# Kernel optimization log

Hardware: AMD Instinct MI355X
Metric: run time of the kernel (lower is better)

The kernel has to match this reference:

```python
"""Hybrid YOCO-style decoder trunk: HGRN2 gated linear recurrence layer(s) followed by
dilated sliding-window attention layer(s) that all read one shared K/V; every layer also
cross-attends into a fixed set of memory tokens, and every layer has a SwiGLU channel mixer.

Inputs:  x   (BATCH, SEQ, D_MODEL) float32, residual stream
         mem (BATCH, 256, D_MODEL) float32, memory tokens
Output:  (BATCH, SEQ, D_MODEL) residual stream after DEPTH layers.
"""
import jax, jax.numpy as jnp
from jax import lax

D_MODEL = 1024
BATCH = 8
SEQ = 4096
DEPTH = 2

N_A_LAYERS = DEPTH // 2
N_B_LAYERS = DEPTH - N_A_LAYERS

HEAD_DIM = 128
A_HEADS = 6
A_WIDTH = A_HEADS * HEAD_DIM
CHUNK = 64

B_HEADS = 6
B_WIDTH = B_HEADS * HEAD_DIM
DILATED_GROUPS = ((128, 1), (512, 4), (2048, 16))
N_GROUPS = len(DILATED_GROUPS)
ROPE_THETA = 10000.0

MEM_TOKENS = 256
MEM_HEADS = 4
MEM_HEAD_DIM = 64
MEM_WIDTH = MEM_HEADS * MEM_HEAD_DIM

MIX_WIDTH = A_WIDTH + MEM_WIDTH
A_COLS = 4 * A_WIDTH + MEM_WIDTH
B_COLS = N_GROUPS * B_WIDTH + MEM_WIDTH
FFN_HIDDEN = ((-(-8 * D_MODEL // 3)) + 255) // 256 * 256
EPS = 1e-6


def rms_norm(x, g):
    xf = x.astype(jnp.float32)
    y = xf * lax.rsqrt(jnp.mean(xf * xf, axis=-1, keepdims=True) + EPS)
    return (y * g.astype(jnp.float32)).astype(x.dtype)


def rope(x, pos):
    dh = x.shape[-1]
    half = dh // 2
    inv = ROPE_THETA ** (-jnp.arange(half, dtype=jnp.float32) / half)
    ang = pos.astype(jnp.float32)[:, None] * inv[None, :]
    cos = jnp.cos(ang)[None, :, None, :]
    sin = jnp.sin(ang)[None, :, None, :]
    xf = x.astype(jnp.float32)
    x1, x2 = xf[..., :half], xf[..., half:]
    out = jnp.concatenate([x1 * cos - x2 * sin, x2 * cos + x1 * sin], axis=-1)
    return out.astype(x.dtype)


def hgrn2_chunkwise(q, f_logit, i, lb):
    """HGRN2: f = lb + (1-lb) sigmoid(.), S_t = diag(f_t) S_{t-1} + (1-f_t) i_t^T, o_t = S_t^T q_t.
    q, f_logit, i: (B, S, H, dk); lb: (H, dk). Returns (B, S, H, dv) float32."""
    Bn, S, H, dk = q.shape
    nC = S // CHUNK
    f = lb + (1.0 - lb) * jax.nn.sigmoid(f_logit.astype(jnp.float32))
    k = 1.0 - f
    logf = jnp.log(f)
    qf = jax.nn.silu(q.astype(jnp.float32))
    vf = i.astype(jnp.float32)

    def chunks(t):
        return t.reshape(Bn, nC, CHUNK, H, t.shape[-1]).transpose(1, 0, 3, 2, 4)

    qc, kc, vc, gc = chunks(qf), chunks(k), chunks(vf), chunks(logf)
    b = jnp.cumsum(gc, axis=3)
    b_end = b[:, :, :, -1:, :]
    q_in = qc * jnp.exp(b)
    k_in = kc * jnp.exp(-b)
    k_out = kc * jnp.exp(b_end - b)
    causal = jnp.tril(jnp.ones((CHUNK, CHUNK), dtype=bool))
    att = jnp.where(causal, jnp.einsum('nbhqd,nbhkd->nbhqk', q_in, k_in), 0.0)
    o_intra = jnp.einsum('nbhqk,nbhke->nbhqe', att, vc)
    decay = jnp.exp(b_end[:, :, :, 0, :])

    def step(state, xs):
        q_n, k_n, v_n, dec = xs
        o_n = jnp.einsum('bhqd,bhde->bhqe', q_n, state)
        state = dec[..., None] * state + jnp.einsum('bhkd,bhke->bhde', k_n, v_n)
        return state, o_n

    s0 = jnp.zeros((Bn, H, dk, vf.shape[-1]), jnp.float32)
    _, o_inter = lax.scan(step, s0, (q_in, k_out, vc, decay))
    o = o_intra + o_inter
    return o.transpose(1, 0, 3, 2, 4).reshape(Bn, S, H, vf.shape[-1])


def dilated_branch(q, k, v, window, dilation):
    """Causal dilated sliding window: query t attends t - j*dilation, j = 0..window/dilation.
    Keys are gathered by stride (residue classes mod dilation), then a banded block
    attention (own block + previous block) runs on each residue subsequence.
    q, k, v: (B, S, H, dh). Returns o (B,S,H,dh) and log-sum-exp (B,S,H) float32."""
    Bn, S, H, dh = q.shape
    span = window // dilation
    blk = span
    L = S // dilation
    nb = -(-L // blk)
    Lp = nb * blk

    def by_residue(t):
        t = t.reshape(Bn, L, dilation, H, dh).transpose(0, 2, 3, 1, 4)
        return jnp.pad(t, ((0, 0), (0, 0), (0, 0), (0, Lp - L), (0, 0)))

    def band(t):
        tp = jnp.pad(t, ((0, 0), (0, 0), (0, 0), (blk, 0), (0, 0)))
        prev = tp[:, :, :, :Lp].reshape(Bn, dilation, H, nb, blk, dh)
        cur = tp[:, :, :, blk:].reshape(Bn, dilation, H, nb, blk, dh)
        return jnp.concatenate([prev, cur], axis=4)

    qb = by_residue(q).reshape(Bn, dilation, H, nb, blk, dh)
    kb = band(by_residue(k))
    vb = band(by_residue(v))
    s = jnp.einsum('brhnqd,brhnkd->brhnqk', qb, kb,
                   preferred_element_type=jnp.float32) * (dh ** -0.5)
    qpos = jnp.arange(nb)[:, None, None] * blk + jnp.arange(blk)[None, :, None]
    kpos = (jnp.arange(nb)[:, None, None] - 1) * blk + jnp.arange(2 * blk)[None, None, :]
    dist = qpos - kpos
    mask = (dist >= 0) & (dist <= span) & (kpos >= 0)
    s = jnp.where(mask, s, -jnp.inf)
    lse = jax.nn.logsumexp(s, axis=-1)
    p = jnp.exp(s - lse[..., None])
    o = jnp.einsum('brhnqk,brhnkd->brhnqd', p.astype(v.dtype), vb)
    o = o.reshape(Bn, dilation, H, Lp, dh)[:, :, :, :L].transpose(0, 3, 1, 2, 4).reshape(Bn, S, H, dh)
    lse = lse.reshape(Bn, dilation, H, Lp)[..., :L].transpose(0, 3, 1, 2).reshape(Bn, S, H)
    return o, lse


def memory_attention(q, mk, mv):
    s = jnp.einsum('bshd,bmhd->bhsm', q, mk,
                   preferred_element_type=jnp.float32) * (q.shape[-1] ** -0.5)
    p = jax.nn.softmax(s, axis=-1)
    return jnp.einsum('bhsm,bmhd->bshd', p.astype(mv.dtype), mv)


def setup_inputs(seed: int = 0) -> dict:
    key = jax.random.key(seed)
    ks = jax.random.split(key, 24)

    def w(k, shape, fan_in):
        return jax.random.normal(k, shape, jnp.float32) * (fan_in ** -0.5)

    def gain(k, shape):
        return 1.0 + 0.02 * jax.random.normal(k, shape, jnp.float32)

    return {
        "x": jax.random.normal(ks[0], (BATCH, SEQ, D_MODEL), jnp.float32),
        "mem": jax.random.normal(ks[1], (BATCH, MEM_TOKENS, D_MODEL), jnp.float32),
        "norm_mix": gain(ks[2], (DEPTH, D_MODEL)),
        "norm_ffn": gain(ks[3], (DEPTH, D_MODEL)),
        "a_w_in": w(ks[4], (N_A_LAYERS, D_MODEL, A_COLS), D_MODEL),
        "a_lb_logits": 0.1 * jax.random.normal(ks[5], (N_A_LAYERS + 1, A_WIDTH), jnp.float32),
        "a_onorm": gain(ks[6], (N_A_LAYERS, A_WIDTH)),
        "b_w_in": w(ks[7], (N_B_LAYERS, D_MODEL, B_COLS), D_MODEL),
        "b_qnorm": gain(ks[8], (N_B_LAYERS, N_GROUPS, HEAD_DIM)),
        "kv_norm": gain(ks[9], (D_MODEL,)),
        "w_kv": w(ks[10], (D_MODEL, 2 * B_WIDTH), D_MODEL),
        "b_knorm": gain(ks[11], (HEAD_DIM,)),
        "mem_norm": gain(ks[12], (DEPTH, D_MODEL)),
        "w_mem_kv": w(ks[13], (DEPTH, D_MODEL, 2 * MEM_WIDTH), D_MODEL),
        "mem_qnorm": gain(ks[14], (DEPTH, MEM_HEAD_DIM)),
        "mem_knorm": gain(ks[15], (DEPTH, MEM_HEAD_DIM)),
        "w_out": w(ks[16], (DEPTH, MIX_WIDTH, D_MODEL), MIX_WIDTH),
        "w_gate_up": w(ks[17], (DEPTH, D_MODEL, 2 * FFN_HIDDEN), D_MODEL),
        "w_down": w(ks[18], (DEPTH, FFN_HIDDEN, D_MODEL), FFN_HIDDEN),
    }


def reference(x, mem, norm_mix, norm_ffn, a_w_in, a_lb_logits, a_onorm, b_w_in, b_qnorm,
              kv_norm, w_kv, b_knorm, mem_norm, w_mem_kv, mem_qnorm, mem_knorm,
              w_out, w_gate_up, w_down):
    Bn, S, _ = x.shape
    pos = jnp.arange(S)
    lb_all = jnp.cumsum(jax.nn.softmax(a_lb_logits.astype(jnp.float32), axis=0), axis=0)
    h = x
    k_sh = None
    v_sh = None
    for l in range(DEPTH):
        xn = rms_norm(h, norm_mix[l])
        mn = rms_norm(mem, mem_norm[l])
        mk, mv = jnp.split(mn @ w_mem_kv[l], 2, axis=-1)
        mk = rms_norm(mk.reshape(Bn, MEM_TOKENS, MEM_HEADS, MEM_HEAD_DIM), mem_knorm[l])
        mv = mv.reshape(Bn, MEM_TOKENS, MEM_HEADS, MEM_HEAD_DIM)
        if l < N_A_LAYERS:
            proj = xn @ a_w_in[l]
            q, f, i, g, mq = jnp.split(proj, [A_WIDTH, 2 * A_WIDTH, 3 * A_WIDTH, 4 * A_WIDTH], axis=-1)
            shp = (Bn, S, A_HEADS, HEAD_DIM)
            o = hgrn2_chunkwise(q.reshape(shp), f.reshape(shp), i.reshape(shp),
                                lb_all[l].reshape(A_HEADS, HEAD_DIM))
            o = rms_norm(o, a_onorm[l].reshape(A_HEADS, HEAD_DIM)) * jax.nn.silu(g.reshape(shp).astype(jnp.float32))
            mix_main = o.reshape(Bn, S, A_WIDTH).astype(h.dtype)
        else:
            j = l - N_A_LAYERS
            proj = xn @ b_w_in[j]
            qs = proj[..., :N_GROUPS * B_WIDTH].reshape(Bn, S, N_GROUPS, B_HEADS, HEAD_DIM)
            mq = proj[..., N_GROUPS * B_WIDTH:]
            outs = []
            lses = []
            for gi, (win, dil) in enumerate(DILATED_GROUPS):
                qg = rope(rms_norm(qs[:, :, gi], b_qnorm[j, gi]), pos)
                o_g, lse_g = dilated_branch(qg, k_sh, v_sh, win, dil)
                outs.append(o_g)
                lses.append(lse_g)
            alpha = jax.nn.softmax(jnp.stack(lses, axis=0), axis=0)
            o = jnp.sum(alpha[..., None] * jnp.stack(outs, axis=0).astype(jnp.float32), axis=0)
            mix_main = o.reshape(Bn, S, B_WIDTH).astype(h.dtype)
        mq = rms_norm(mq.reshape(Bn, S, MEM_HEADS, MEM_HEAD_DIM), mem_qnorm[l])
        mo = memory_attention(mq, mk, mv).reshape(Bn, S, MEM_WIDTH)
        h = h + jnp.concatenate([mix_main, mo.astype(h.dtype)], axis=-1) @ w_out[l]
        gt, up = jnp.split(rms_norm(h, norm_ffn[l]) @ w_gate_up[l], 2, axis=-1)
        h = h + (jax.nn.silu(gt) * up) @ w_down[l]
        if l == N_A_LAYERS - 1:
            k_sh, v_sh = jnp.split(rms_norm(h, kv_norm) @ w_kv, 2, axis=-1)
            k_sh = rope(rms_norm(k_sh.reshape(Bn, S, B_HEADS, HEAD_DIM), b_knorm), pos)
            v_sh = v_sh.reshape(Bn, S, B_HEADS, HEAD_DIM)
    return h
```

## Files before the change

### kernel.hip

```cpp
#include <hip/hip_runtime.h>
#include <stdint.h>

typedef unsigned short bf16_t;
typedef short bf16x8 __attribute__((ext_vector_type(8)));
typedef float f32x4 __attribute__((ext_vector_type(4)));
typedef unsigned u32x4 __attribute__((ext_vector_type(4)));
typedef unsigned u32x2 __attribute__((ext_vector_type(2)));

constexpr int DM = 1024, BATCH = 8, SEQ = 4096, T = BATCH * SEQ;
constexpr int HD = 128, NH = 6, AW = 768;
constexpr int MEMT = 256, MH = 4, MHD = 64, MW = 256, MROWS = BATCH * MEMT;
constexpr int A_COLS = 4 * AW + MW;
constexpr int B_COLS = 3 * AW + MW;
constexpr int KVB_COLS = 2 * AW + B_COLS;
constexpr int FFN = 2816;
constexpr float EPS = 1e-6f;
constexpr float LOG2E = 1.4426950408889634f;

constexpr size_t MiB = 1u << 20;
constexpr size_t WS_WA    = 0;
constexpr size_t WS_WKVB  = WS_WA + 7 * MiB;
constexpr size_t WS_WO    = WS_WKVB + 8 * MiB;
constexpr size_t WS_WGU   = WS_WO + 4 * MiB;
constexpr size_t WS_WD    = WS_WGU + 22 * MiB;
constexpr size_t WS_WMKV  = WS_WD + 11 * MiB;
constexpr size_t WS_SMALL = WS_WMKV + 2 * MiB;
constexpr size_t SM_LB = 0, SM_COS = 4096, SM_SIN = SM_COS + 4096 * 64 * 4, SM_SS0 = SM_SIN + 4096 * 64 * 4,
                 SM_SS1 = SM_SS0 + T * 4, SM_SS2 = SM_SS1 + T * 4, SM_SS3 = SM_SS2 + T * 4, SM_SSM = SM_SS3 + T * 4, SM_END = SM_SSM + MROWS * 4;
static_assert(SM_END <= 4 * MiB, "small");
constexpr size_t WS_XB    = WS_SMALL + 4 * MiB;
constexpr size_t WS_MEMB  = WS_XB + 64 * MiB;
constexpr size_t WS_MK    = WS_MEMB + 4 * MiB;
constexpr size_t WS_MV    = WS_MK + 2 * MiB;
constexpr size_t WS_R1    = WS_MV + 2 * MiB;
constexpr size_t WS_QS    = WS_R1;
constexpr size_t WS_VV    = WS_QS + 48 * MiB;
constexpr size_t WS_SG    = WS_VV + 48 * MiB;
constexpr size_t WS_MQ0   = WS_SG + 48 * MiB;
constexpr size_t WS_LF    = WS_MQ0 + 16 * MiB;
constexpr size_t WS_MIX   = WS_R1 + 256 * MiB;
constexpr size_t WS_TMP   = WS_MIX + 64 * MiB;
constexpr size_t WS_ACT   = WS_R1;
constexpr size_t WS_TMP2  = WS_ACT + 176 * MiB;
constexpr size_t WS_KR    = WS_R1;
constexpr size_t WS_VS    = WS_KR + 48 * MiB;
constexpr size_t WS_QG    = WS_VS + 48 * MiB;
constexpr size_t WS_MQ1   = WS_QG + 144 * MiB;
constexpr size_t WS_LSE   = WS_TMP;
constexpr size_t WS_END   = 512 * MiB;

__device__ __forceinline__ float bf2f(bf16_t v) { return __uint_as_float((unsigned)v << 16); }
__device__ __forceinline__ bf16_t f2bf(float f) { unsigned u = __float_as_uint(f); return (bf16_t)((u + 0x7fffu + ((u >> 16) & 1u)) >> 16); }
__device__ __forceinline__ float silu_f(float v) { return v / (1.f + __expf(-v)); }
__device__ __forceinline__ float wave_sum(float v) {
#pragma unroll
    for (int o = 1; o < 64; o <<= 1) v += __shfl_xor(v, o);
    return v;
}
__device__ __forceinline__ float wave_max(float v) {
#pragma unroll
    for (int o = 1; o < 64; o <<= 1) v = fmaxf(v, __shfl_xor(v, o));
    return v;
}

namespace nv {
__global__ void wt_kernel(const float* __restrict__ W, const float* __restrict__ gain, bf16_t* __restrict__ out, int K, int N, int row_off) {
    __shared__ float tile[32][33];
    const int n0 = blockIdx.x * 32, k0 = blockIdx.y * 32;
    const int tx = threadIdx.x & 31, ty = threadIdx.x >> 5;
    for (int i = ty; i < 32; i += 8) tile[i][tx] = W[(size_t)(k0 + i) * N + n0 + tx] * (gain ? gain[k0 + i] : 1.f);
    __syncthreads();
    for (int i = ty; i < 32; i += 8) out[(size_t)(row_off + n0 + i) * K + k0 + tx] = f2bf(tile[tx][i]);
}
__global__ void rows_kernel(const float* __restrict__ x, bf16_t* __restrict__ xb, float* __restrict__ ss, int rows) {
    const int row = blockIdx.x * 4 + (threadIdx.x >> 6), lane = threadIdx.x & 63;
    if (row >= rows) return;
    const f32x4* xr = (const f32x4*)(x + (size_t)row * DM) + lane;
    float s = 0.f;
#pragma unroll
    for (int j = 0; j < 4; ++j) { f32x4 v = xr[64 * j]; s += v.x * v.x + v.y * v.y + v.z * v.z + v.w * v.w;
        u32x2 o; o.x = f2bf(v.x) | ((unsigned)f2bf(v.y) << 16); o.y = f2bf(v.z) | ((unsigned)f2bf(v.w) << 16);
        *((u32x2*)(xb + (size_t)row * DM) + lane + 64 * j) = o; }
    s = wave_sum(s);
    if (lane == 0) ss[row] = s;
}
__global__ void misc_kernel(const float* __restrict__ lb_logits, float* __restrict__ sm) {
    const int i = blockIdx.x * blockDim.x + threadIdx.x;
    if (i < AW) { const float a0 = lb_logits[i], a1 = lb_logits[AW + i]; const float m = fmaxf(a0, a1); const float e0 = expf(a0 - m), e1 = expf(a1 - m); sm[SM_LB / 4 + i] = e0 / (e0 + e1); }
    if (i < 4096 * 64) { const int pos = i >> 6, fi = i & 63; const float inv = powf(10000.f, -(float)fi / 64.f); const float ang = (float)pos * inv;
        sm[SM_COS / 4 + i] = cosf(ang); sm[SM_SIN / 4 + i] = sinf(ang); }
    if (i < T) { sm[SM_SS1 / 4 + i] = 0.f; sm[SM_SS2 / 4 + i] = 0.f; sm[SM_SS3 / 4 + i] = 0.f; }
}
__global__ __launch_bounds__(256) void gemm_kernel(const bf16_t* __restrict__ A, const bf16_t* __restrict__ Bt, float* __restrict__ C, int K, int ldc) {
    const int wave = threadIdx.x >> 6, lane = threadIdx.x & 63, r = lane & 15, g = lane >> 4;
    const int m0 = blockIdx.y * 128 + (wave >> 1) * 64, n0 = blockIdx.x * 128 + (wave & 1) * 64;
    f32x4 acc[4][4];
#pragma unroll
    for (int i = 0; i < 4; ++i)
#pragma unroll
        for (int j = 0; j < 4; ++j) acc[i][j] = (f32x4){0.f, 0.f, 0.f, 0.f};
    for (int k0 = 0; k0 < K; k0 += 32) {
        bf16x8 a[4], b[4];
#pragma unroll
        for (int i = 0; i < 4; ++i) a[i] = *(const bf16x8*)(A + (size_t)(m0 + 16 * i + r) * K + k0 + 8 * g);
#pragma unroll
        for (int j = 0; j < 4; ++j) b[j] = *(const bf16x8*)(Bt + (size_t)(n0 + 16 * j + r) * K + k0 + 8 * g);
#pragma unroll
        for (int i = 0; i < 4; ++i)
#pragma unroll
            for (int j = 0; j < 4; ++j) acc[i][j] = __builtin_amdgcn_mfma_f32_16x16x32_bf16(a[i], b[j], acc[i][j], 0, 0, 0);
    }
#pragma unroll
// ... 79 lines not shown
__global__ __launch_bounds__(256) void hgrn_kernel(const bf16_t* __restrict__ QS, const float* __restrict__ LF, const bf16_t* __restrict__ VV, const bf16_t* __restrict__ SG,
                                                   const float* __restrict__ onorm, bf16_t* MIX) {
    __shared__ float qs[128], kk[128], ff[128], vv[128], part[256], red[2];
    const int b = blockIdx.x / NH, h = blockIdx.x % NH, tid = threadIdx.x, dv = tid & 127, half = tid >> 7;
    float S[64];
#pragma unroll
    for (int i = 0; i < 64; ++i) S[i] = 0.f;
    for (int t = 0; t < SEQ; ++t) {
        const size_t off = (size_t)(b * SEQ + t) * AW + h * 128;
        if (tid < 128) { const float f = __expf(LF[off + tid]); ff[tid] = f; kk[tid] = 1.f - f; qs[tid] = bf2f(QS[off + tid]); vv[tid] = bf2f(VV[off + tid]); }
        __syncthreads();
        const float v = vv[dv]; float o = 0.f;
#pragma unroll
        for (int i = 0; i < 64; ++i) { const int dk = half * 64 + i; S[i] = ff[dk] * S[i] + kk[dk] * v; o += S[i] * qs[dk]; }
        part[tid] = o;
        __syncthreads();
        if (tid < 128) { o = part[tid] + part[tid + 128]; const float s2 = wave_sum(o * o); if ((tid & 63) == 0) red[tid >> 6] = s2; part[tid] = o; }
        __syncthreads();
        if (tid < 128) { const float r2 = rsqrtf((red[0] + red[1]) * (1.f / 128.f) + EPS);
            MIX[(size_t)(b * SEQ + t) * DM + h * 128 + tid] = f2bf(part[tid] * r2 * onorm[h * 128 + tid] * bf2f(SG[off + tid])); }
    }
}
__global__ __launch_bounds__(256) void memattn_kernel(const bf16_t* __restrict__ MQ, const bf16_t* __restrict__ MK, const bf16_t* __restrict__ MV, bf16_t* MIX) {
    __shared__ float qsh[4][64];
    const int w = threadIdx.x >> 6, lane = threadIdx.x & 63;
    const int item = blockIdx.x * 4 + w, row = item >> 2, hd = item & 3, b = row / SEQ;
    qsh[w][lane] = bf2f(MQ[(size_t)row * MW + hd * 64 + lane]);
    __syncthreads();
    float s[4], m = -1e30f;
#pragma unroll
    for (int j = 0; j < 4; ++j) { const bf16_t* kr = MK + ((size_t)(b * MEMT + lane + 64 * j)) * MW + hd * 64; float a = 0.f;
        for (int c8 = 0; c8 < 8; ++c8) { const bf16x8 kv = *(const bf16x8*)(kr + 8 * c8);
#pragma unroll
            for (int e = 0; e < 8; ++e) a += qsh[w][c8 * 8 + e] * bf2f((bf16_t)kv[e]); }
        s[j] = a; m = fmaxf(m, a); }
    m = wave_max(m);
    float l = 0.f;
#pragma unroll
    for (int j = 0; j < 4; ++j) { s[j] = exp2f(s[j] - m); l += s[j]; }
    l = wave_sum(l);
    float o = 0.f;
#pragma unroll
    for (int j = 0; j < 4; ++j)
        for (int kq = 0; kq < 64; ++kq) { const float p = __shfl(s[j], kq); o += p * bf2f(MV[((size_t)(b * MEMT + kq + 64 * j)) * MW + hd * 64 + lane]); }
    MIX[(size_t)row * DM + AW + hd * 64 + lane] = f2bf(o / l);
}
__global__ __launch_bounds__(256) void dilattn_kernel(const bf16_t* __restrict__ QG, const bf16_t* __restrict__ KR, const bf16_t* __restrict__ VS, bf16_t* MIX) {
    __shared__ float qsh[4][3][128];
    const int w = threadIdx.x >> 6, lane = threadIdx.x & 63;
    const int item = blockIdx.x * 4 + w, row = item / NH, h = item % NH, b = row / SEQ, t = row % SEQ;
#pragma unroll
    for (int g = 0; g < 3; ++g) { qsh[w][g][lane] = bf2f(QG[((size_t)g * T + row) * AW + h * 128 + lane]); qsh[w][g][64 + lane] = bf2f(QG[((size_t)g * T + row) * AW + h * 128 + 64 + lane]); }
    __syncthreads();
    float s[3][3]; float m = -1e30f;
#pragma unroll
    for (int g = 0; g < 3; ++g) { const int dil = g == 0 ? 1 : (g == 1 ? 4 : 16);
#pragma unroll
        for (int jj = 0; jj < 3; ++jj) { const int j = lane + 64 * jj; const int pk = t - j * dil; float a = -1e30f;
            if (j <= 128 && pk >= 0) { const bf16_t* kr = KR + ((size_t)(b * SEQ + pk)) * AW + h * 128; a = 0.f; for (int c8 = 0; c8 < 16; ++c8) { const bf16x8 kv = *(const bf16x8*)(kr + 8 * c8);
#pragma unroll
                for (int e = 0; e < 8; ++e) a += qsh[w][g][c8 * 8 + e] * bf2f((bf16_t)kv[e]); } }
            s[g][jj] = a; m = fmaxf(m, a); } }
    m = wave_max(m);
    float l = 0.f;
#pragma unroll
    for (int g = 0; g < 3; ++g)
#pragma unroll
        for (int jj = 0; jj < 3; ++jj) { const float p = s[g][jj] > -1e29f ? exp2f(s[g][jj] - m) : 0.f; s[g][jj] = p; l += p; }
    l = wave_sum(l);
    float o0 = 0.f, o1 = 0.f;
#pragma unroll
    for (int g = 0; g < 3; ++g) { const int dil = g == 0 ? 1 : (g == 1 ? 4 : 16);
#pragma unroll
        for (int jj = 0; jj < 3; ++jj) {
            const int nk = jj < 2 ? 64 : 1;
            for (int kq = 0; kq < nk; ++kq) { const int j = kq + 64 * jj; const int pk = t - j * dil; if (pk < 0) break;
                const float p = __shfl(s[g][jj], kq);
                const bf16_t* vr = VS + ((size_t)(b * SEQ + pk)) * AW + h * 128;
                o0 += p * bf2f(vr[lane]); o1 += p * bf2f(vr[64 + lane]); } } }
    MIX[(size_t)row * DM + h * 128 + lane] = f2bf(o0 / l); MIX[(size_t)row * DM + h * 128 + 64 + lane] = f2bf(o1 / l);
}
}

#include <hip/hip_cooperative_groups.h>
namespace cg = cooperative_groups;
#define LAS __attribute__((address_space(3)))
#define GAS __attribute__((address_space(1)))

constexpr int NTHREADS = 512, NWAVES = 8;
constexpr int RING_BYTES = 131072;
constexpr int XSCR_OFF = RING_BYTES;
constexpr int LDS_BYTES = 147456;

__host__ __device__ __forceinline__ int rho_of(int r) { return 16 * ((r >> 2) & 1) + 4 * (r >> 3) + (r & 3); }
__host__ __device__ __forceinline__ int slot_std(int c) { return (c & ~31) + rho_of(c & 31); }
__host__ __device__ __forceinline__ int slot_rope(int d) { return 32 * ((d & 63) >> 4) + 16 * (d >> 6) + (d & 15); }
__host__ __device__ __forceinline__ int slot_mq(int c) { return 128 * ((c >> 5) & 1) + 32 * (c >> 6) + rho_of(c & 31); }
enum { MAP_WA = 0, MAP_KV = 1, MAP_BIN = 2, MAP_STD = 3, MAP_GU = 4, MAP_MKV0 = 5, MAP_MKV1 = 6 };
__device__ __forceinline__ int dst_row(int map, int n) {
    switch (map) {
    case MAP_WA:  return n < 3072 ? (n & ~127) + slot_std(n & 127) : 3072 + slot_mq(n - 3072);
    case MAP_KV:  return n < 768 ? (n & ~127) + slot_rope(n & 127) : (n & ~127) + slot_std(n & 127);
    case MAP_BIN: return n < 2304 ? 1536 + (n & ~127) + slot_rope(n & 127) : 3840 + slot_mq(n - 2304);
    case MAP_STD: return (n & ~127) + slot_std(n & 127);
    case MAP_GU:  return n < FFN ? 256 * (n >> 7) + slot_std(n & 127) : 256 * ((n - FFN) >> 7) + 128 + slot_std((n - FFN) & 127);
    case MAP_MKV0: return n < 256 ? slot_mq(n) : 256 + ((n - 256) & ~127) + slot_std((n - 256) & 127);
    default:       return 512 + (n < 256 ? slot_mq(n) : 256 + ((n - 256) & ~127) + slot_std((n - 256) & 127));
    }
}

typedef float f32x2_t __attribute__((ext_vector_type(2))); typedef __bf16 bf16x2_t __attribute__((ext_vector_type(2)));
__device__ __forceinline__ unsigned cvt_pk_bf16(float lo, float hi) { f32x2_t v = {lo, hi}; bf16x2_t b = __builtin_convertvector(v, bf16x2_t); return __builtin_bit_cast(unsigned, b); }
__device__ __forceinline__ float fast_sigmoid(float v) { return __builtin_amdgcn_rcpf(1.f + __builtin_amdgcn_exp2f(-LOG2E * v)); }
__device__ __forceinline__ float fast_silu(float v) { return v * fast_sigmoid(v); }

namespace pg8 {
constexpr int BM = 256, BK = 64, HALF = 128, HTB = HALF * BK * 2, STAGE_BYTES = 8 * HTB, NXCD = 8, WGM = 8;
__host__ __device__ __forceinline__ int lds_byte(int r, int c) { const int st = (r >> 4) * 2 + (c >> 5), rr = r & 15, cc = c & 31, ob = rr * 64 + cc * 2; return st * 1024 + (ob ^ (((ob >> 9) & 1) << 5)); }
__host__ __device__ __forceinline__ void stage_rc(int b, int& R, int& C) { const int st = b / 1024, sb = b % 1024, swz = sb ^ (((sb >> 9) & 1) << 5); R = (st >> 1) * 16 + swz / 64; C = (st & 1) * 32 + (swz % 64) / 2; }
struct Unit { int pm, pn; };
struct StaticOrder {
    int nM, nN, nwg, G, c;
    __device__ void init(int M, int N, int G_, int c_) { nM = M / BM; nN = N / BM; nwg = nM * nN; G = G_; c = c_; }
    __device__ bool next(int i, Unit& u) const {
        const long L = (long)i * G + c; if (L >= nwg) return false;
        int wgid = (int)L; { const int q = nwg / NXCD, r = nwg % NXCD, xcd = wgid % NXCD, off = wgid / NXCD; wgid = (xcd < r ? xcd * (q + 1) : r * (q + 1) + (xcd - r) * q) + off; }
        const int nig = WGM * nN, gid = wgid / nig, fm = gid * WGM, gsz = (nM - fm) < WGM ? (nM - fm) : WGM;
        u.pm = fm + ((wgid % nig) % gsz); u.pn = (wgid % nig) / gsz; return true;
    }
};
typedef f32x4 Acc[2][2][4][2];

template <class Epi>
__device__ __forceinline__ void gemm_phase(LAS unsigned char* lds, const bf16_t* A, const bf16_t* Bt, int M, int N, int K, const StaticOrder& S, const Epi& E) {
    int tid = threadIdx.x; asm volatile("" : "+v"(tid));
    const int wid = __builtin_amdgcn_readfirstlane(tid >> 6), lane = tid & 63, wr = wid >> 2, wc = wid & 3, fr = lane & 15, fq = lane >> 4;
    const int nt = K / BK;
    unsigned voff[2];
#pragma unroll
    for (int i = 0; i < 2; ++i) { int R, C; stage_rc(tid * 16 + i * 8192, R, C); voff[i] = (unsigned)(R * K + C) * 2u; }
    const size_t kstep = (size_t)(BK * 2);
    const size_t hstep = (size_t)HALF * K * 2;
    const size_t tstep = 2 * hstep;
    const unsigned ldsw = (unsigned)wid * 1024u;
    const int aoff = lds_byte(wr * 64 + fr, fq * 8), boff = lds_byte(wc * 32 + fr, fq * 8);
#define PG8_SA(b, h) (((b) * 2 + (h)) * HTB)
#define PG8_SB(b, h) ((4 + (b) * 2 + (h)) * HTB)
#define PG8_STAGE(bufoff, gbase) do { _Pragma("unroll") for (int _i = 0; _i < 2; ++_i) \
        __builtin_amdgcn_global_load_lds((const unsigned*)((const char*)(gbase) + voff[_i]), (LAS unsigned*)(lds + (bufoff) + ldsw + _i * 8192), 16, 0, 0); } while (0)
#define PG8_LDA(dst, b, h) do { _Pragma("unroll") for (int m = 0; m < 4; ++m) _Pragma("unroll") for (int k = 0; k < 2; ++k) dst[m][k] = *(const LAS bf16x8*)(lds + PG8_SA(b, h) + aoff + m * 2048 + k * 1024); } while (0)
#define PG8_LDB(dst, b, h) do { _Pragma("unroll") for (int n = 0; n < 2; ++n) _Pragma("unroll") for (int k = 0; k < 2; ++k) dst[n][k] = *(const LAS bf16x8*)(lds + PG8_SB(b, h) + boff + n * 2048 + k * 1024); } while (0)
#define PG8_MMA(ai, bj, At, Bt_) do { __builtin_amdgcn_s_setprio(1); _Pragma("unroll") for (int m = 0; m < 4; ++m) _Pragma("unroll") for (int n = 0; n < 2; ++n) _Pragma("unroll") for (int k = 0; k < 2; ++k) \
        acc[ai][bj][m][n] = __builtin_amdgcn_mfma_f32_16x16x32_bf16(Bt_[n][k], At[m][k], acc[ai][bj][m][n], 0, 0, 0); __builtin_amdgcn_s_setprio(0); } while (0)
#define PG8_WAIT_V(n) asm volatile("s_waitcnt vmcnt(" #n ")" ::: "memory")
#define PG8_WAIT_L(n) asm volatile("s_waitcnt lgkmcnt(" #n ")" ::: "memory")
#define PG8_BAR __builtin_amdgcn_s_barrier()
#define PG8_SCHED __builtin_amdgcn_sched_barrier(0)
    Unit cur, nxt; int ui = 0;
    if (!S.next(0, cur)) return;
    Acc acc;
#pragma unroll
    for (int a = 0; a < 2; ++a)
#pragma unroll
        for (int b = 0; b < 2; ++b)
#pragma unroll
            for (int m = 0; m < 4; ++m)
#pragma unroll
                for (int n = 0; n < 2; ++n) acc[a][b][m][n] = (f32x4){0.f, 0.f, 0.f, 0.f};
    bf16x8 At[4][2], B0[2][2], B1[2][2];
    const char* cA = (const char*)A + (size_t)cur.pm * tstep; const char* cB = (const char*)Bt + (size_t)cur.pn * tstep;
    PG8_STAGE(PG8_SB(0, 0), cB); PG8_STAGE(PG8_SB(0, 1), cB + hstep); PG8_STAGE(PG8_SA(0, 0), cA); PG8_STAGE(PG8_SA(0, 1), cA + hstep);
    if (wr == 1) PG8_BAR;
    PG8_WAIT_V(2); PG8_BAR;
    PG8_STAGE(PG8_SB(1, 0), cB + kstep); PG8_STAGE(PG8_SA(1, 0), cA + kstep); PG8_STAGE(PG8_SB(1, 1), cB + hstep + kstep);
    PG8_WAIT_V(6); PG8_BAR;
// ... 359 lines not shown
    float S[8];
#pragma unroll
    for (int i = 0; i < 8; ++i) S[i] = 0.f;
#pragma unroll 4
    for (int c = 0; c < 64; ++c) { const size_t un = (size_t)(bh * 64 + c);
        u32x4* p = (u32x4*)(DS + un * 16384 + (size_t)e8 * 8);
        const u32x4 dsv = *p; const f32x4 d0 = *(const f32x4*)(DEC + un * 128 + dk0), d1 = *(const f32x4*)(DEC + un * 128 + dk0 + 4);
        u32x4 o; o.x = cvt_pk_bf16(S[0], S[1]); o.y = cvt_pk_bf16(S[2], S[3]); o.z = cvt_pk_bf16(S[4], S[5]); o.w = cvt_pk_bf16(S[6], S[7]);
        *p = o;
        const unsigned wv[4] = {dsv.x, dsv.y, dsv.z, dsv.w};
#pragma unroll
        for (int i = 0; i < 4; ++i) { const float dl = (i < 2 ? d0 : d1)[(2 * i) & 3], dh = (i < 2 ? d0 : d1)[(2 * i + 1) & 3];
            S[2 * i] = dl * S[2 * i] + __uint_as_float(wv[i] << 16); S[2 * i + 1] = dh * S[2 * i + 1] + __uint_as_float(wv[i] & 0xffff0000u); } }
}
__device__ __forceinline__ void hgC_unit(LAS unsigned char* lds, int u, const float* LF, const bf16_t* QS, const bf16_t* VV, const bf16_t* SG, const bf16_t* SP, const float* onorm, bf16_t* MIX, int tid) {
    LAS unsigned char* QI = lds;
    LAS unsigned char* KI = lds + 16384;
    LAS unsigned char* Vimg = lds + 32768;
    LAS unsigned char* STi = lds + 49152;
    LAS unsigned char* AT = lds + 81920;
    LAS float* tot = (LAS float*)(lds + 90112);
    LAS float* red = (LAS float*)(lds + 92160);
    const int lane = tid & 63, w = __builtin_amdgcn_readfirstlane(tid >> 6), g = lane >> 4, lq = lane & 15;
    const int bh = u >> 6, c = u & 63, b = bh / NH, h = bh % NH; const size_t rowbase = (size_t)b * SEQ + 64 * c;
    float lf[16], bc[16], bend;
    hg_cumsum(tot, LF, rowbase, h, tid, lf, bc, bend);
    const int d = tid & 127, rg = tid >> 7;
#pragma unroll
    for (int i = 0; i < 16; ++i) { const int t = 16 * rg + i; const float q = bf2f(QS[(rowbase + t) * AW + h * 128 + d]);
        const float eb = ex(bc[i]);
        const unsigned a = off_b(t, d >> 3) + (d & 7) * 2;
        *(LAS bf16_t*)(QI + a) = (bf16_t)(cvt_pk_bf16(q * eb, 0.f) & 0xffffu);
        *(LAS bf16_t*)(KI + a) = (bf16_t)(cvt_pk_bf16((1.f - ex(lf[i])) * __builtin_amdgcn_rcpf(eb), 0.f) & 0xffffu); }
#pragma unroll
    for (int i = 0; i < 2; ++i) { const int idx = i * 512 + tid, row = idx >> 4, ch = idx & 15;
        *(LAS u32x4*)(Vimg + off_b(row, ch)) = *(const u32x4*)(VV + (rowbase + row) * AW + h * 128 + ch * 8); }
#pragma unroll
    for (int i = 0; i < 4; ++i) { const int idx = i * 512 + tid, row = idx >> 4, ch = idx & 15;
        *(LAS u32x4*)(STi + off_b(row, ch)) = *(const u32x4*)(SP + (size_t)u * 16384 + row * 128 + ch * 8); }
    LDS_BARRIER();
    { const int ti = w & 3;
#pragma unroll
      for (int k2 = 0; k2 < 2; ++k2) { const int si = 2 * (w >> 2) + k2; f32x4 acc = (f32x4){0.f, 0.f, 0.f, 0.f};
        if (si <= ti) {
#pragma unroll
            for (int s = 0; s < 4; ++s) acc = MFMA16(*(const LAS bf16x8*)(KI + rowrd16(lane, si, s)), *(const LAS bf16x8*)(QI + rowrd16(lane, ti, s)), acc);
        }
        const int t = 16 * ti + lq, s0 = 16 * si + 4 * g;
        u32x2 ow; ow.x = cvt_pk_bf16(s0 <= t ? acc[0] : 0.f, s0 + 1 <= t ? acc[1] : 0.f); ow.y = cvt_pk_bf16(s0 + 2 <= t ? acc[2] : 0.f, s0 + 3 <= t ? acc[3] : 0.f);
        *(LAS u32x2*)(AT + off_h(t, s0 >> 3) + (s0 & 7) * 2) = ow; } }
    LDS_BARRIER();
    const int ti = w & 3, jh = w >> 2;
    bf16x8 aq[4], aa[2];
#pragma unroll
    for (int s = 0; s < 4; ++s) aq[s] = *(const LAS bf16x8*)(QI + rowrd16(lane, ti, s));
#pragma unroll
    for (int s = 0; s < 2; ++s) aa[s] = *(const LAS bf16x8*)(AT + off_h(16 * ti + lq, 4 * s + g));
    f32x4 o[4]; float ssq[4] = {0.f, 0.f, 0.f, 0.f};
#pragma unroll
    for (int jj = 0; jj < 4; ++jj) { const int j = 4 * jh + jj; f32x4 acc = (f32x4){0.f, 0.f, 0.f, 0.f};
#pragma unroll
        for (int s = 0; s < 4; ++s) acc = MFMA16(aq[s], *(const LAS bf16x8*)(STi + rowrd16(lane, j, s)), acc);
#pragma unroll
        for (int ks = 0; ks < 2; ++ks) { const s16x4 lo = tr_read(Vimg + trrd(lane, 32 * ks + 8 * g, j)), hi = tr_read(Vimg + trrd(lane, 32 * ks + 8 * g + 4, j));
            acc = MFMA16(aa[ks], cat8(lo, hi), acc); }
        o[jj] = acc;
#pragma unroll
        for (int e = 0; e < 4; ++e) ssq[e] += acc[e] * acc[e]; }
#pragma unroll
    for (int e = 0; e < 4; ++e) { float s = ssq[e]; s += __shfl_xor(s, 1); s += __shfl_xor(s, 2); s += __shfl_xor(s, 4); s += __shfl_xor(s, 8); ssq[e] = s; }
    if (lq == 0) {
#pragma unroll
        for (int e = 0; e < 4; ++e) red[(16 * ti + 4 * g + e) * 2 + jh] = ssq[e]; }
    LDS_BARRIER();
#pragma unroll
    for (int e = 0; e < 4; ++e) { const int t = 16 * ti + 4 * g + e; const float r2 = __builtin_amdgcn_rsqf((red[t * 2] + red[t * 2 + 1]) * (1.f / 128.f) + EPS);
#pragma unroll
        for (int jj = 0; jj < 4; ++jj) { const int dv = 16 * (4 * jh + jj) + lq; const size_t ro = rowbase + t;
            const float gt = bf2f(SG[ro * AW + h * 128 + dv]);
            MIX[ro * DM + h * 128 + dv] = (bf16_t)(cvt_pk_bf16(o[jj][e] * r2 * onorm[h * 128 + dv] * gt, 0.f) & 0xffffu); } }
    LDS_BARRIER();
}

struct Args {
    const float* in[19]; float* out; unsigned char* ws; int ph_lo, ph_hi;
};
enum { PH_PRO = 0, PH_GEMM1 = 1, PH_WO0 = 5, PH_GU0 = 6, PH_DN0 = 7, PH_KVB = 8, PH_WO1 = 11, PH_GU1 = 12, PH_DN1 = 13, PH_END = 14 };

__device__ __forceinline__ void p0_transpose_item(const float* W, const float* gain, int K, int N, bf16_t* WT, int map, LAS float* scr, int item, int lane) {
    const int nblk = N / 32, kb = item / nblk, nb = item % nblk, k0 = 64 * kb, n0 = 32 * nb;
#pragma unroll 8
    for (int i = 0; i < 32; ++i) { const int kk = 2 * i + (lane >> 5); scr[kk * 33 + (lane & 31)] = W[(size_t)(k0 + kk) * N + n0 + (lane & 31)] * (gain ? gain[k0 + kk] : 1.f); }
    asm volatile("s_waitcnt lgkmcnt(0)" ::: "memory");
    const int c = lane & 7;
#pragma unroll
    for (int j = 0; j < 4; ++j) { const int n = (lane >> 3) + 8 * j; const LAS float* s = scr + (8 * c) * 33 + n;
        u32x4 o; o.x = cvt_pk_bf16(s[0 * 33], s[1 * 33]); o.y = cvt_pk_bf16(s[2 * 33], s[3 * 33]); o.z = cvt_pk_bf16(s[4 * 33], s[5 * 33]); o.w = cvt_pk_bf16(s[6 * 33], s[7 * 33]);
        *(u32x4*)(WT + (size_t)dst_row(map, n0 + n) * K + k0 + 8 * c) = o; }
    asm volatile("s_waitcnt lgkmcnt(0)" ::: "memory");
}
__device__ __forceinline__ void p0_row(const float* xrow, bf16_t* orow, float* ss, int lane) {
    const f32x4* xr = (const f32x4*)xrow + lane; f32x4 v[4]; float s = 0.f;
#pragma unroll
    for (int j = 0; j < 4; ++j) { v[j] = xr[64 * j]; s += (v[j].x * v[j].x + v[j].y * v[j].y) + (v[j].z * v[j].z + v[j].w * v[j].w); }
    s = wave_sum(s);
#pragma unroll
    for (int j = 0; j < 4; ++j) { u32x2 o; o.x = cvt_pk_bf16(v[j].x, v[j].y); o.y = cvt_pk_bf16(v[j].z, v[j].w); *((u32x2*)orow + lane + 64 * j) = o; }
    if (lane == 0) *ss = s;
}

__global__ void __launch_bounds__(NTHREADS, 2) mk_fwd(Args args) {
    extern __shared__ __attribute__((aligned(16))) unsigned char lds_raw[];
    LAS unsigned char* lds = (LAS unsigned char*)lds_raw;
    const int G = gridDim.x, bx = blockIdx.x;
    const int vcu = (G % 8 == 0) ? (bx % 8) * (G / 8) + bx / 8 : bx;
    const float* x = (const float*)(const GAS float*)args.in[0]; const float* mem = (const float*)(const GAS float*)args.in[1]; const float* norm_mix = (const float*)(const GAS float*)args.in[2]; const float* norm_ffn = (const float*)(const GAS float*)args.in[3];
    const float* a_w_in = (const float*)(const GAS float*)args.in[4]; const float* a_lb = (const float*)(const GAS float*)args.in[5]; const float* a_onorm = (const float*)(const GAS float*)args.in[6]; const float* b_w_in = (const float*)(const GAS float*)args.in[7]; const float* b_qnorm = (const float*)(const GAS float*)args.in[8];
    const float* kv_norm = (const float*)(const GAS float*)args.in[9]; const float* w_kv = (const float*)(const GAS float*)args.in[10]; const float* b_knorm = (const float*)(const GAS float*)args.in[11]; const float* mem_norm = (const float*)(const GAS float*)args.in[12]; const float* w_mem_kv = (const float*)(const GAS float*)args.in[13];
    const float* mem_qnorm = (const float*)(const GAS float*)args.in[14]; const float* mem_knorm = (const float*)(const GAS float*)args.in[15]; const float* w_out = (const float*)(const GAS float*)args.in[16]; const float* w_gate_up = (const float*)(const GAS float*)args.in[17]; const float* w_down = (const float*)(const GAS float*)args.in[18];
#define WSP(type, name, off) type* name = (type*)(GAS type*)(wsp + (off))
#define PHASE_PTRS GAS unsigned char* wsp = (GAS unsigned char*)args.ws; asm volatile("" : "+s"(wsp)); float* sm = (float*)(GAS float*)(wsp + WS_SMALL); (void)sm
    float* H = (float*)(GAS float*)args.out;
    const int lo = args.ph_lo, hi = args.ph_hi;
    cg::grid_group grid = cg::this_grid();
#define IN(k) (lo <= (k) && (k) < hi)
#define SEAM(k) do { if (IN(k) && IN((k) + 1)) grid.sync(); } while (0)

    if (IN(PH_PRO)) {
        PHASE_PTRS;
        WSP(bf16_t, WA, WS_WA); WSP(bf16_t, WKVB, WS_WKVB); WSP(bf16_t, WO, WS_WO); WSP(bf16_t, WGU, WS_WGU); WSP(bf16_t, WD, WS_WD); WSP(bf16_t, WMKV, WS_WMKV);
        WSP(bf16_t, XB, WS_XB); WSP(bf16_t, MEMB, WS_MEMB);
        float* LB = sm + SM_LB / 4; float* COS = sm + SM_COS / 4; float* SIN = sm + SM_SIN / 4; float* SS0 = sm + SM_SS0 / 4; float* SS1 = sm + SM_SS1 / 4; float* SS2 = sm + SM_SS2 / 4; float* SS3 = sm + SM_SS3 / 4; float* SSM = sm + SM_SSM / 4;
        int tid = threadIdx.x; asm volatile("" : "+v"(tid)); const int lane = tid & 63, wave = __builtin_amdgcn_readfirstlane(tid >> 6);
        LAS float* scr = (LAS float*)(lds + wave * 16384);
        const int gw = vcu * NWAVES + wave, NGW = G * NWAVES;
        int base = 0;
#define WJOB(W_, g_, K_, N_, o_, map_) do { const int ni_ = ((K_) / 64) * ((N_) / 32); int first_ = gw - (base % NGW); if (first_ < 0) first_ += NGW; \
            for (int it = first_; it < ni_; it += NGW) p0_transpose_item(W_, g_, K_, N_, o_, map_, scr, it, lane); base += ni_; } while (0)
        WJOB(a_w_in, norm_mix, DM, A_COLS, WA, MAP_WA);
        WJOB(w_kv, kv_norm, DM, 2 * AW, WKVB, MAP_KV);
        WJOB(b_w_in, norm_mix + DM, DM, B_COLS, WKVB, MAP_BIN);
        WJOB(w_out, (const float*)nullptr, DM, DM, WO, MAP_STD);
        WJOB(w_out + (size_t)DM * DM, (const float*)nullptr, DM, DM, WO + (size_t)DM * DM, MAP_STD);
        WJOB(w_gate_up, norm_ffn, DM, 2 * FFN, WGU, MAP_GU);
        WJOB(w_gate_up + (size_t)DM * 2 * FFN, norm_ffn + DM, DM, 2 * FFN, WGU + (size_t)2 * FFN * DM, MAP_GU);
        WJOB(w_down, (const float*)nullptr, FFN, DM, WD, MAP_STD);
        WJOB(w_down + (size_t)FFN * DM, (const float*)nullptr, FFN, DM, WD + (size_t)DM * FFN, MAP_STD);
        WJOB(w_mem_kv, mem_norm, DM, 512, WMKV, MAP_MKV0);
        WJOB(w_mem_kv + (size_t)DM * 512, mem_norm + DM, DM, 512, WMKV, MAP_MKV1);
#undef WJOB
        for (int m = gw; m < T; m += NGW) p0_row(x + (size_t)m * DM, XB + (size_t)m * DM, SS0 + m, lane);
        for (int m = gw; m < MROWS; m += NGW) p0_row(mem + (size_t)m * DM, MEMB + (size_t)m * DM, SSM + m, lane);
        const int gt = vcu * NTHREADS + tid, NGT = G * NTHREADS;
        for (int i = gt; i < 4096 * 64; i += NGT) { const int pos = i >> 6, fi = i & 63; const float inv = powf(10000.f, -(float)fi / 64.f); const float ang = (float)pos * inv;
            COS[i] = cosf(ang); SIN[i] = sinf(ang); }
        for (int i = gt; i < T; i += NGT) { SS1[i] = 0.f; SS2[i] = 0.f; SS3[i] = 0.f; }
        for (int i = gt; i < AW; i += NGT) { const float a0 = a_lb[i], a1 = a_lb[AW + i]; const float mx = fmaxf(a0, a1); const float e0 = expf(a0 - mx), e1 = expf(a1 - mx); LB[i] = e0 / (e0 + e1); }
        asm volatile("s_waitcnt vmcnt(0) lgkmcnt(0)" ::: "memory"); __syncthreads();
    }
    SEAM(PH_PRO);
    if (IN(PH_GEMM1)) {
        PHASE_PTRS;
        WSP(bf16_t, WA, WS_WA); WSP(bf16_t, WMKV, WS_WMKV); WSP(bf16_t, XB, WS_XB); WSP(bf16_t, MEMB, WS_MEMB); WSP(bf16_t, MK, WS_MK); WSP(bf16_t, MV, WS_MV);
        WSP(bf16_t, QS, WS_QS); WSP(bf16_t, VV, WS_VV); WSP(bf16_t, SG, WS_SG); WSP(bf16_t, MQ0, WS_MQ0); WSP(float, LF, WS_LF);
        float* LB = sm + SM_LB / 4; float* SS0 = sm + SM_SS0 / 4; float* SSM = sm + SM_SSM / 4;
        { pg8::StaticOrder S; S.init(MROWS, 1024, G, (bx + G / 2) % G);
          pg8::EpiMemKV E{SSM, mem_knorm, MK, MV};
          pg8::gemm_phase(lds, MEMB, WMKV, MROWS, 1024, DM, S, E); }
        { pg8::StaticOrder S; S.init(T, A_COLS, G, bx);
          pg8::EpiInproj0 E{SS0, LB, mem_qnorm, QS, LF, VV, SG, MQ0};
          pg8::gemm_phase(lds, XB, WA, T, A_COLS, DM, S, E); }
    }
    SEAM(PH_GEMM1);
    if (IN(2)) { PHASE_PTRS; WSP(float, LF, WS_LF); WSP(bf16_t, VV, WS_VV); WSP(bf16_t, MQ0, WS_MQ0); WSP(bf16_t, MK, WS_MK); WSP(bf16_t, MV, WS_MV); WSP(bf16_t, MIX, WS_MIX);
        bf16_t* DS = (bf16_t*)H; float* DEC = H + (size_t)24 * 1024 * 1024;
        int tid = threadIdx.x; asm volatile("" : "+v"(tid));
#pragma unroll 1
        for (int i = 0; i < HG_UNITS / 256; ++i) { const int u = vcu * (HG_UNITS / 256) + i; if (G == 256) hgA_unit(lds, u, LF, VV, DS, DEC, tid); }
#pragma unroll 1
        for (int i = 0; i < 4; ++i) { const int u = vcu * 4 + i; if (G == 256) mem_unit(lds, u, MQ0, MK, MV, MIX, tid); }
    }
    SEAM(2);
    if (IN(3)) { bf16_t* DS = (bf16_t*)H; const float* DEC = H + (size_t)24 * 1024 * 1024;
        int tid = threadIdx.x; asm volatile("" : "+v"(tid));
#pragma unroll 1
        for (int it = bx * NTHREADS + tid; it < BATCH * NH * 2048; it += G * NTHREADS) hgB_item(it, DS, DEC);
    }
    SEAM(3);
    if (IN(4)) { PHASE_PTRS; WSP(float, LF, WS_LF); WSP(bf16_t, QS, WS_QS); WSP(bf16_t, VV, WS_VV); WSP(bf16_t, SG, WS_SG); WSP(bf16_t, MIX, WS_MIX);
        const bf16_t* SP = (const bf16_t*)H;
        int tid = threadIdx.x; asm volatile("" : "+v"(tid));
#pragma unroll 1
        for (int i = 0; i < HG_UNITS / 256; ++i) { const int u = vcu * (HG_UNITS / 256) + i; if (G == 256) hgC_unit(lds, u, LF, QS, VV, SG, SP, a_onorm, MIX, tid); }
    }
    SEAM(4);
#pragma unroll 1
    for (int l = 0; l < 2; ++l) {
        const int pb = l == 0 ? PH_WO0 : PH_WO1;
        if (IN(pb)) { PHASE_PTRS; WSP(bf16_t, WO, WS_WO); WSP(bf16_t, XB, WS_XB); WSP(bf16_t, MIX, WS_MIX); float* SS1 = sm + SM_SS1 / 4; float* SS3 = sm + SM_SS3 / 4;
            pg8::StaticOrder S; S.init(T, DM, G, bx);
            pg8::EpiResid E{l == 0 ? x : (const float*)H, H, XB, l == 0 ? SS1 : SS3};
            pg8::gemm_phase(lds, MIX, WO + (size_t)l * DM * DM, T, DM, DM, S, E); }
        SEAM(pb);
        if (IN(pb + 1)) { PHASE_PTRS; WSP(bf16_t, WGU, WS_WGU); WSP(bf16_t, XB, WS_XB); WSP(bf16_t, ACT, WS_ACT); float* SS1 = sm + SM_SS1 / 4; float* SS3 = sm + SM_SS3 / 4;
            pg8::StaticOrder S; S.init(T, 2 * FFN, G, bx);
            pg8::EpiGateUp E{l == 0 ? SS1 : SS3, ACT};
            pg8::gemm_phase(lds, XB, WGU + (size_t)l * 2 * FFN * DM, T, 2 * FFN, DM, S, E); }
        SEAM(pb + 1);
        if (IN(pb + 2)) { PHASE_PTRS; WSP(bf16_t, WD, WS_WD); WSP(bf16_t, XB, WS_XB); WSP(bf16_t, ACT, WS_ACT); float* SS2 = sm + SM_SS2 / 4;
            pg8::StaticOrder S; S.init(T, DM, G, bx);
            pg8::EpiResid E{(const float*)H, H, l == 0 ? XB : (bf16_t*)nullptr, SS2};
            pg8::gemm_phase(lds, ACT, WD + (size_t)l * DM * FFN, T, DM, FFN, S, E); }
        if (l == 0) {
            SEAM(PH_DN0);
            if (IN(PH_KVB)) { PHASE_PTRS; WSP(bf16_t, WKVB, WS_WKVB); WSP(bf16_t, XB, WS_XB); WSP(bf16_t, KR, WS_KR); WSP(bf16_t, VS, WS_VS); WSP(bf16_t, QG, WS_QG); WSP(bf16_t, MQ1, WS_MQ1);
                float* COS = sm + SM_COS / 4; float* SIN = sm + SM_SIN / 4; float* SS2 = sm + SM_SS2 / 4;
                pg8::StaticOrder S; S.init(T, KVB_COLS, G, bx);
                pg8::EpiKVB E{SS2, b_knorm, b_qnorm, mem_qnorm + 64, COS, SIN, KR, VS, QG, MQ1};
                pg8::gemm_phase(lds, XB, WKVB, T, KVB_COLS, DM, S, E); }
            SEAM(PH_KVB);
            if (IN(9)) { PHASE_PTRS; WSP(bf16_t, KR, WS_KR); WSP(bf16_t, VS, WS_VS); WSP(bf16_t, QG, WS_QG); WSP(bf16_t, MQ1, WS_MQ1); WSP(bf16_t, MK, WS_MK); WSP(bf16_t, MV, WS_MV); WSP(bf16_t, MIX, WS_MIX); WSP(float, LSE, WS_LSE);
                int tid = threadIdx.x; asm volatile("" : "+v"(tid));
#pragma unroll 1
                for (int i = 0; i < 18; ++i) { const int u = vcu * 18 + i; if (G == 256) dil_unit(lds, u, KR, VS, QG, LSE, tid); }
#pragma unroll 1
                for (int i = 0; i < 4; ++i) { const int u = vcu * 4 + i; if (G == 256) mem_unit(lds, u, MQ1, MK + (size_t)MROWS * MW, MV + (size_t)MROWS * MW, MIX, tid); }
            }
            SEAM(9);
            if (IN(10)) { PHASE_PTRS; WSP(bf16_t, QG, WS_QG); WSP(bf16_t, MIX, WS_MIX); WSP(float, LSE, WS_LSE);
                int tid = threadIdx.x; asm volatile("" : "+v"(tid));
#pragma unroll 1
                for (int it = bx * NTHREADS + tid; it < T * 96; it += G * NTHREADS) { const int row = it / 96, c8 = it % 96, h = c8 >> 4;
                    const float l0 = LSE[(size_t)row * NH + h], l1 = LSE[((size_t)T + row) * NH + h], l2 = LSE[((size_t)2 * T + row) * NH + h];
                    const float mm = fmaxf(l0, fmaxf(l1, l2)); float w0 = __builtin_amdgcn_exp2f(l0 - mm), w1 = __builtin_amdgcn_exp2f(l1 - mm), w2 = __builtin_amdgcn_exp2f(l2 - mm);
                    const float wi = __builtin_amdgcn_rcpf(w0 + w1 + w2); w0 *= wi; w1 *= wi; w2 *= wi;
                    const u32x4 a = *(const u32x4*)(QG + (size_t)row * AW + c8 * 8), bq = *(const u32x4*)(QG + ((size_t)T + row) * AW + c8 * 8), cq = *(const u32x4*)(QG + ((size_t)2 * T + row) * AW + c8 * 8);
                    const unsigned av[4] = {a.x, a.y, a.z, a.w}, bv[4] = {bq.x, bq.y, bq.z, bq.w}, cv[4] = {cq.x, cq.y, cq.z, cq.w}; unsigned ov[4];
#pragma unroll
                    for (int i = 0; i < 4; ++i) { const float lo = w0 * __uint_as_float(av[i] << 16) + w1 * __uint_as_float(bv[i] << 16) + w2 * __uint_as_float(cv[i] << 16);
                        const float hi = w0 * __uint_as_float(av[i] & 0xffff0000u) + w1 * __uint_as_float(bv[i] & 0xffff0000u) + w2 * __uint_as_float(cv[i] & 0xffff0000u); ov[i] = cvt_pk_bf16(lo, hi); }
                    *(u32x4*)(MIX + (size_t)row * DM + c8 * 8) = (u32x4){ov[0], ov[1], ov[2], ov[3]}; }
            }
            SEAM(10);
        }
    }
#undef IN
#undef SEAM
}

static int g_grid = 0;
static void launch_mk(Args& a, int lo, int hi, hipStream_t stream) {
    a.ph_lo = lo; a.ph_hi = hi;
    void* kargs[] = {&a};
    hipLaunchCooperativeKernel((const void*)mk_fwd, dim3(g_grid), dim3(NTHREADS), kargs, LDS_BYTES, stream);
}
extern "C" void kernel_launch(void* const* d_in, const int* in_sizes, int n_in, void* d_out, int out_size, void* d_ws, size_t ws_size, hipStream_t stream) {
    if (ws_size < WS_END || n_in != 19 || out_size != T * DM) return;
    if (g_grid == 0) {
        int dev = 0, cus = 0, per_cu = 0;
        hipGetDevice(&dev); hipDeviceGetAttribute(&cus, hipDeviceAttributeMultiprocessorCount, dev);
        hipFuncSetAttribute((const void*)mk_fwd, hipFuncAttributeMaxDynamicSharedMemorySize, LDS_BYTES);
        hipOccupancyMaxActiveBlocksPerMultiprocessor(&per_cu, (const void*)mk_fwd, NTHREADS, LDS_BYTES);
        (void)hipGetLastError();
        g_grid = (per_cu >= 1) ? cus : -1;
    }
    if (g_grid < 0) return;
    const float* x = (const float*)d_in[0];
    const float* a_onorm = (const float*)d_in[6];
    char* ws = (char*)d_ws;
    float* sm = (float*)(ws + WS_SMALL);
    bf16_t* MK = (bf16_t*)(ws + WS_MK); bf16_t* MV = (bf16_t*)(ws + WS_MV);
    bf16_t* QS = (bf16_t*)(ws + WS_QS); bf16_t* VV = (bf16_t*)(ws + WS_VV); bf16_t* SG = (bf16_t*)(ws + WS_SG); bf16_t* MQ0 = (bf16_t*)(ws + WS_MQ0);
    float* LF = (float*)(ws + WS_LF);
    bf16_t* KR = (bf16_t*)(ws + WS_KR); bf16_t* VS = (bf16_t*)(ws + WS_VS); bf16_t* QG = (bf16_t*)(ws + WS_QG); bf16_t* MQ1 = (bf16_t*)(ws + WS_MQ1);
    bf16_t* MIX = (bf16_t*)(ws + WS_MIX);
    Args a{};
    for (int i = 0; i < 19; ++i) a.in[i] = (const float*)d_in[i];
    a.out = (float*)d_out; a.ws = (unsigned char*)d_ws;

    launch_mk(a, PH_PRO, PH_END, stream);
}
```

Measured before the change: 2.729 ms.

## Replace cooperative grid.sync with hierarchical per-XCD atomic barrier

```diff
diff --git a/kernel.hip b/kernel.hip
--- a/kernel.hip
+++ b/kernel.hip
@@ -27,7 +27,8 @@
 constexpr size_t WS_SMALL = WS_WMKV + 2 * MiB;
 constexpr size_t SM_LB = 0, SM_COS = 4096, SM_SIN = SM_COS + 4096 * 64 * 4, SM_SS0 = SM_SIN + 4096 * 64 * 4,
                  SM_SS1 = SM_SS0 + T * 4, SM_SS2 = SM_SS1 + T * 4, SM_SS3 = SM_SS2 + T * 4, SM_SSM = SM_SS3 + T * 4, SM_END = SM_SSM + MROWS * 4;
-static_assert(SM_END <= 4 * MiB, "small");
+static_assert(SM_END <= 3 * MiB, "small");
+constexpr size_t WS_CTL = WS_WMKV + 2 * MiB + 3 * MiB + 512 * 1024;
 constexpr size_t WS_XB    = WS_SMALL + 4 * MiB;
 constexpr size_t WS_MEMB  = WS_XB + 64 * MiB;
 constexpr size_t WS_MK    = WS_MEMB + 4 * MiB;
@@ -273,8 +274,6 @@
 }
 }
 
-#include <hip/hip_cooperative_groups.h>
-namespace cg = cooperative_groups;
 #define LAS __attribute__((address_space(3)))
 #define GAS __attribute__((address_space(1)))
 
@@ -282,6 +281,7 @@
 constexpr int RING_BYTES = 131072;
 constexpr int XSCR_OFF = RING_BYTES;
 constexpr int LDS_BYTES = 147456;
+constexpr int MISC_OFF = LDS_BYTES - 256;
 
 __host__ __device__ __forceinline__ int rho_of(int r) { return 16 * ((r >> 2) & 1) + 4 * (r >> 3) + (r & 3); }
 __host__ __device__ __forceinline__ int slot_std(int c) { return (c & ~31) + rho_of(c & 31); }
@@ -807,6 +807,68 @@
     LDS_BARRIER();
 }
 
+
+#define XB_TMO      128
+#define XB_XCNT(j)  (256  + 64 * (j))
+#define XB_XSUB(j)  (1280 + 64 * (j))
+#define XB_XGEN(j)  (2304 + 64 * (j))
+#define XB_TOP      3328
+#define XB_TOPGEN   3392
+#define XCD_BAR_WORDS 3456
+#define XB_SPIN_CAP (1u << 18)
+__device__ __forceinline__ unsigned xb_ld(unsigned* p)              { return __hip_atomic_load(p, __ATOMIC_RELAXED, __HIP_MEMORY_SCOPE_AGENT); }
+__device__ __forceinline__ unsigned xb_add(unsigned* p, unsigned v) { return __hip_atomic_fetch_add(p, v, __ATOMIC_RELAXED, __HIP_MEMORY_SCOPE_AGENT); }
+__device__ __forceinline__ unsigned xb_xcc_id() { return (unsigned)__builtin_amdgcn_s_getreg((3 << 11) | 20) & 0xFu; }
+#define XB_SPIN(cond, bar) do { unsigned _sp = 0; while (cond) { __builtin_amdgcn_s_sleep(1); \
+    if ((++_sp & 255u) == 0u) { if (xb_ld(&(bar)[XB_TMO])) break; if (_sp > XB_SPIN_CAP) { atomicAdd(&(bar)[XB_TMO], 1u); break; } } } } while (0)
+struct XcdBarrier { unsigned* bar; unsigned x; volatile LAS unsigned* st; };
+__device__ __forceinline__ XcdBarrier xcd_barrier_post(unsigned* bar, volatile LAS unsigned* st) {
+    XcdBarrier b; b.bar = bar; b.x = xb_xcc_id(); b.st = st;
+    if (threadIdx.x == 0) (void)xb_add(&bar[XB_XCNT(b.x)], 1u);
+    return b;
+}
+__device__ __forceinline__ void xcd_barrier_complete(unsigned* bar, unsigned x, unsigned& nloc, unsigned& nx) {
+    const unsigned G = gridDim.x * gridDim.y * gridDim.z;
+    unsigned sum, cnt, mine, sp = 0u;
+    for (;;) {
+        sum = 0u; cnt = 0u; mine = 0u;
+#pragma unroll
+        for (unsigned j = 0; j < 16; ++j) { const unsigned c = xb_ld(&bar[XB_XCNT(j)]); sum += c; cnt += (c > 0u) ? 1u : 0u; mine = (j == x) ? c : mine; }
+        if (sum == G) break;
+        __builtin_amdgcn_s_sleep(1);
+        if ((++sp & 255u) == 0u) { if (xb_ld(&bar[XB_TMO])) break; if (sp > XB_SPIN_CAP) { atomicAdd(&bar[XB_TMO], 1u); break; } }
+    }
+    nloc = mine > 0u ? mine : 1u; nx = cnt > 0u ? cnt : 1u;
+}
+__device__ __forceinline__ void xcd_barrier(const XcdBarrier& b) {
+    asm volatile("s_waitcnt vmcnt(0)" ::: "memory");
+    __syncthreads();
+    if (threadIdx.x == 0) {
+        unsigned* bar = b.bar;
+        __builtin_amdgcn_s_waitcnt(0);
+        unsigned nloc = b.st[0], nx = b.st[1];
+        if (nloc == 0u) { xcd_barrier_complete(bar, b.x, nloc, nx); b.st[0] = nloc; b.st[1] = nx; }
+        const unsigned old = xb_add(&bar[XB_XSUB(b.x)], 1u);
+        const unsigned gen = old / nloc;
+        if (old + 1u == (gen + 1u) * nloc) {
+            __builtin_amdgcn_fence(__ATOMIC_RELEASE, "agent");
+            asm volatile("s_waitcnt vmcnt(0)" ::: "memory");
+            const unsigned og = xb_add(&bar[XB_TOP], 1u);
+            const unsigned tg = og / nx;
+            if (og + 1u == (tg + 1u) * nx) xb_add(&bar[XB_TOPGEN], 1u);
+            else XB_SPIN(xb_ld(&bar[XB_TOPGEN]) == tg, bar);
+            __builtin_amdgcn_fence(__ATOMIC_ACQUIRE, "agent");
+            xb_add(&bar[XB_XGEN(b.x)], 1u);
+            asm volatile("s_waitcnt vmcnt(0)" ::: "memory");
+        } else {
+            XB_SPIN(xb_ld(&bar[XB_XGEN(b.x)]) == gen, bar);
+            __builtin_amdgcn_fence(__ATOMIC_ACQUIRE, "agent");
+            asm volatile("s_waitcnt vmcnt(0)" ::: "memory");
+        }
+    }
+    __syncthreads();
+}
+
 struct Args {
     const float* in[19]; float* out; unsigned char* ws; int ph_lo, ph_hi;
 };
@@ -847,9 +909,12 @@
 #define PHASE_PTRS GAS unsigned char* wsp = (GAS unsigned char*)args.ws; asm volatile("" : "+s"(wsp)); float* sm = (float*)(GAS float*)(wsp + WS_SMALL); (void)sm
     float* H = (float*)(GAS float*)args.out;
     const int lo = args.ph_lo, hi = args.ph_hi;
-    cg::grid_group grid = cg::this_grid();
+    volatile LAS unsigned* MISC = (volatile LAS unsigned*)(lds + MISC_OFF);
+    if (threadIdx.x < 16) MISC[threadIdx.x] = 0u;
+    __syncthreads();
+    const XcdBarrier gbar = xcd_barrier_post((unsigned*)((GAS unsigned char*)args.ws + WS_CTL), MISC);
 #define IN(k) (lo <= (k) && (k) < hi)
-#define SEAM(k) do { if (IN(k) && IN((k) + 1)) grid.sync(); } while (0)
+#define SEAM(k) do { if (IN(k) && IN((k) + 1)) xcd_barrier(gbar); } while (0)
 
     if (IN(PH_PRO)) {
         PHASE_PTRS;
@@ -977,7 +1042,7 @@
 static void launch_mk(Args& a, int lo, int hi, hipStream_t stream) {
     a.ph_lo = lo; a.ph_hi = hi;
     void* kargs[] = {&a};
-    hipLaunchCooperativeKernel((const void*)mk_fwd, dim3(g_grid), dim3(NTHREADS), kargs, LDS_BYTES, stream);
+    (void)kargs; hipLaunchKernelGGL(mk_fwd, dim3(g_grid), dim3(NTHREADS), LDS_BYTES, stream, a);
 }
 extern "C" void kernel_launch(void* const* d_in, const int* in_sizes, int n_in, void* d_out, int out_size, void* d_ws, size_t ws_size, hipStream_t stream) {
     if (ws_size < WS_END || n_in != 19 || out_size != T * DM) return;
@@ -1003,5 +1068,6 @@
     for (int i = 0; i < 19; ++i) a.in[i] = (const float*)d_in[i];
     a.out = (float*)d_out; a.ws = (unsigned char*)d_ws;
 
+    hipMemsetAsync((char*)d_ws + WS_CTL, 0, 16384, stream);
     launch_mk(a, PH_PRO, PH_END, stream);
 }
```

After: 2.417 ms. -11.4%, faster.
